# Performance work log

Hardware: AMD Instinct MI355X
Metric: run time of the kernel (lower is better)

## Reference

```python
"""Hybrid bidirectional encoder trunk (Hymba-style parallel head groups), run for two request batches with shared weights.

Each of DEPTH layers:
  h = RMSNorm(x)                                   (sandwich pre-norm)
  [u | v | q | k | vv] = h @ w_in                  (one combined input projection)
  group A (8 channel groups x 128): chunked gMLP spatial gating, gelu(u) * (W_s LN(gelu(v)) + b) over chunks of 128 positions
  group B (8 heads x 128): partial-rotary (first 32 dims, theta 5e5) dilated sliding-window attention, every head evaluated under
           (window, dilation) = (128,1), (512,4), (2048,16) with keys split evenly on both sides and gathered by stride;
           the three outputs are merged per position and head with weights proportional to their softmax denominators
  mix = concat(RMSNorm_A(out_A), RMSNorm_B(out_B)) @ w_o
  x = x + RMSNorm(mix)                             (sandwich post-norm)
  x = x + RMSNorm(SwiGLU(RMSNorm(x)))
Inputs: x_prompt (BATCH, SEQ, D_MODEL), x_sample (DEC_BATCH, DEC_SEQ, D_MODEL), per-layer weights stacked on a leading DEPTH axis.
Outputs: (y_prompt (BATCH, SEQ, D_MODEL), y_sample (DEC_BATCH, DEC_SEQ, D_MODEL)).
"""
import jax, jax.numpy as jnp
from jax import lax

D_MODEL = 2048
BATCH = 1
SEQ = 8192
DEPTH = 4
DEC_BATCH = 1
DEC_SEQ = 16384

HEAD_DIM = 128
N_GROUPS_A = 8
N_HEADS_B = 8
WIDTH_A = N_GROUPS_A * HEAD_DIM
WIDTH_B = N_HEADS_B * HEAD_DIM
MIX_WIDTH = WIDTH_A + WIDTH_B
PROJ_WIDTH = 2 * WIDTH_A + 3 * WIDTH_B
CHUNK = 128
DILATED_PATTERNS = ((128, 1), (512, 4), (2048, 16))
ROT_DIM = HEAD_DIM // 4
ROPE_THETA = 500000.0
D_FF = ((8 * D_MODEL + 3 * 256 - 1) // (3 * 256)) * 256
EPS = 1e-6
NEG_INF = -1e30


def rms_norm(x, gain):
    x32 = x.astype(jnp.float32)
    y = x32 * lax.rsqrt(jnp.mean(x32 * x32, axis=-1, keepdims=True) + EPS)
    return (y * gain.astype(jnp.float32)).astype(x.dtype)


def partial_rope(x):
    S = x.shape[1]
    half = ROT_DIM // 2
    inv_freq = ROPE_THETA ** (-jnp.arange(half, dtype=jnp.float32) / half)
    ang = jnp.arange(S, dtype=jnp.float32)[:, None] * inv_freq[None, :]
    cos = jnp.cos(ang)[None, :, None, :]
    sin = jnp.sin(ang)[None, :, None, :]
    xr = x[..., :ROT_DIM].astype(jnp.float32)
    x1, x2 = xr[..., :half], xr[..., half:]
    rot = jnp.concatenate([x1 * cos - x2 * sin, x2 * cos + x1 * sin], axis=-1)
    return jnp.concatenate([rot.astype(x.dtype), x[..., ROT_DIM:]], axis=-1)


def chunked_spatial_gating(u, v, v_gain, ws, bias):
    B, S, _ = u.shape
    u = jax.nn.gelu(u.astype(jnp.float32))
    v = jax.nn.gelu(v.astype(jnp.float32)).reshape(B, S // CHUNK, CHUNK, N_GROUPS_A, HEAD_DIM)
    mu = jnp.mean(v, axis=-1, keepdims=True)
    var = jnp.mean(jnp.square(v - mu), axis=-1, keepdims=True)
    v = (v - mu) * lax.rsqrt(var + EPS) * v_gain.astype(jnp.float32).reshape(N_GROUPS_A, HEAD_DIM)
    mixed = jnp.einsum('gts,bnsgc->bntgc', ws.astype(jnp.float32), v) + bias.astype(jnp.float32).T[:, :, None]
    return (u * mixed.reshape(B, S, WIDTH_A)).astype(v_gain.dtype)


def dilated_window_attention(q, k, v, window, dilation):
    B, S, H, Dh = q.shape
    R = window // (2 * dilation)
    L = S // dilation
    pad = (-L) % R
    Lp = L + pad
    nb = Lp // R

    def to_sub(t):
        return t.reshape(B, L, dilation, H, Dh).astype(jnp.float32)

    qs = jnp.pad(to_sub(q), ((0, 0), (0, pad), (0, 0), (0, 0), (0, 0)))
    ks = jnp.pad(to_sub(k), ((0, 0), (R, pad + R), (0, 0), (0, 0), (0, 0)))
    vs = jnp.pad(to_sub(v), ((0, 0), (R, pad + R), (0, 0), (0, 0), (0, 0)))
    qb = qs.reshape(B, nb, R, dilation, H, Dh)

    def neighbours(t):
        tb = t.reshape(B, nb + 2, R, dilation, H, Dh)
        return jnp.concatenate([tb[:, :-2], tb[:, 1:-1], tb[:, 2:]], axis=2)

    kb = neighbours(ks)
    vb = neighbours(vs)
    scores = jnp.einsum('bnqrhd,bnkrhd->bnrhqk', qb, kb) * (Dh ** -0.5)
    qi = jnp.arange(nb)[:, None] * R + jnp.arange(R)[None, :]
    kj = jnp.arange(nb)[:, None] * R - R + jnp.arange(3 * R)[None, :]
    valid = (jnp.abs(qi[:, :, None] - kj[:, None, :]) <= R) & (kj[:, None, :] >= 0) & (kj[:, None, :] < L)
    scores = jnp.where(valid[None, :, None, None], scores, NEG_INF)
    m = jnp.max(scores, axis=-1, keepdims=True)
    p = jnp.exp(scores - m)
    l = jnp.sum(p, axis=-1)
    o = jnp.einsum('bnrhqk,bnkrhd->bnqrhd', p, vb)
    l_t = l.transpose(0, 1, 4, 2, 3)
    o = o / l_t[..., None]
    lse = m[..., 0].transpose(0, 1, 4, 2, 3) + jnp.log(l_t)
    o = o.reshape(B, Lp, dilation, H, Dh)[:, :L].reshape(B, S, H, Dh)
    lse = lse.reshape(B, Lp, dilation, H)[:, :L].reshape(B, S, H)
    return o, lse


def dilated_mixture_attention(q, k, v):
    outs = []
    lses = []
    for window, dilation in DILATED_PATTERNS:
        o, lse = dilated_window_attention(q, k, v, window, dilation)
        outs.append(o)
        lses.append(lse)
    w = jax.nn.softmax(jnp.stack(lses, axis=0), axis=0)
    return jnp.sum(w[..., None] * jnp.stack(outs, axis=0), axis=0)


def encoder_layer(x, g_mix_pre, w_in, gmlp_v_gain, gmlp_ws, gmlp_bias, out_gain_a, out_gain_b,
                  w_o, g_mix_post, g_ffn_pre, w_gate, w_up, w_down, g_ffn_post):
    B, S, _ = x.shape
    h = rms_norm(x, g_mix_pre)
    proj = h @ w_in
    u, va, q, k, vv = jnp.split(proj, [WIDTH_A, 2 * WIDTH_A, 2 * WIDTH_A + WIDTH_B, 2 * WIDTH_A + 2 * WIDTH_B], axis=-1)
    a_out = chunked_spatial_gating(u, va, gmlp_v_gain, gmlp_ws, gmlp_bias)
    q = partial_rope(q.reshape(B, S, N_HEADS_B, HEAD_DIM))
    k = partial_rope(k.reshape(B, S, N_HEADS_B, HEAD_DIM))
    vv = vv.reshape(B, S, N_HEADS_B, HEAD_DIM)
    b_out = dilated_mixture_attention(q, k, vv).reshape(B, S, WIDTH_B).astype(x.dtype)
    merged = jnp.concatenate([rms_norm(a_out, out_gain_a), rms_norm(b_out, out_gain_b)], axis=-1)
    x = x + rms_norm(merged @ w_o, g_mix_post)
    h = rms_norm(x, g_ffn_pre)
    f = (jax.nn.silu(h @ w_gate) * (h @ w_up)) @ w_down
    return x + rms_norm(f, g_ffn_post)


def trunk(x, g_mix_pre, w_in, gmlp_v_gain, gmlp_ws, gmlp_bias, out_gain_a, out_gain_b,
          w_o, g_mix_post, g_ffn_pre, w_gate, w_up, w_down, g_ffn_post):
    for l in range(DEPTH):
        x = encoder_layer(x, g_mix_pre[l], w_in[l], gmlp_v_gain[l], gmlp_ws[l], gmlp_bias[l],
                          out_gain_a[l], out_gain_b[l], w_o[l], g_mix_post[l], g_ffn_pre[l],
                          w_gate[l], w_up[l], w_down[l], g_ffn_post[l])
    return x


def setup_inputs(seed: int = 0) -> dict:
    key = jax.random.key(seed)
    ks = jax.random.split(key, 20)
    f32 = jnp.float32

    def nrm(k, shape, scale):
        return jax.random.normal(k, shape, f32) * scale

    def gain(k, shape):
        return 1.0 + 0.05 * jax.random.normal(k, shape, f32)

    return {
        'x_prompt': jax.random.normal(ks[0], (BATCH, SEQ, D_MODEL), f32),
        'x_sample': jax.random.normal(ks[1], (DEC_BATCH, DEC_SEQ, D_MODEL), f32),
        'g_mix_pre': gain(ks[2], (DEPTH, D_MODEL)),
        'w_in': nrm(ks[3], (DEPTH, D_MODEL, PROJ_WIDTH), D_MODEL ** -0.5),
        'gmlp_v_gain': gain(ks[4], (DEPTH, WIDTH_A)),
        'gmlp_ws': nrm(ks[5], (DEPTH, N_GROUPS_A, CHUNK, CHUNK), CHUNK ** -0.5),
        'gmlp_bias': nrm(ks[6], (DEPTH, N_GROUPS_A, CHUNK), 0.02),
        'out_gain_a': gain(ks[7], (DEPTH, WIDTH_A)),
        'out_gain_b': gain(ks[8], (DEPTH, WIDTH_B)),
        'w_o': nrm(ks[9], (DEPTH, MIX_WIDTH, D_MODEL), MIX_WIDTH ** -0.5),
        'g_mix_post': gain(ks[10], (DEPTH, D_MODEL)),
        'g_ffn_pre': gain(ks[11], (DEPTH, D_MODEL)),
        'w_gate': nrm(ks[12], (DEPTH, D_MODEL, D_FF), D_MODEL ** -0.5),
        'w_up': nrm(ks[13], (DEPTH, D_MODEL, D_FF), D_MODEL ** -0.5),
        'w_down': nrm(ks[14], (DEPTH, D_FF, D_MODEL), D_FF ** -0.5),
        'g_ffn_post': gain(ks[15], (DEPTH, D_MODEL)),
    }


def reference(x_prompt, x_sample, g_mix_pre, w_in, gmlp_v_gain, gmlp_ws, gmlp_bias, out_gain_a, out_gain_b,
              w_o, g_mix_post, g_ffn_pre, w_gate, w_up, w_down, g_ffn_post):
    y_prompt = trunk(x_prompt, g_mix_pre, w_in, gmlp_v_gain, gmlp_ws, gmlp_bias, out_gain_a, out_gain_b,
                     w_o, g_mix_post, g_ffn_pre, w_gate, w_up, w_down, g_ffn_post)
    y_sample = trunk(x_sample, g_mix_pre, w_in, gmlp_v_gain, gmlp_ws, gmlp_bias, out_gain_a, out_gain_b,
                     w_o, g_mix_post, g_ffn_pre, w_gate, w_up, w_down, g_ffn_post)
    return (y_prompt, y_sample)
```

## Files before the change

kernel.hip:

```cpp
#include <hip/hip_runtime.h>
#include <hip/hip_cooperative_groups.h>
#include <cstdio>
#include <cstdint>
namespace cg = cooperative_groups;
#ifndef REP_GEMM
#define REP_GEMM 1
#endif
#ifndef REP_MIX
#define REP_MIX 1
#endif
#ifndef REP_ATT
#define REP_ATT 1
#endif
#ifndef REP_PRO
#define REP_PRO 1
#endif
__device__ __forceinline__ int fresh_lane() { int l; asm volatile("v_mbcnt_lo_u32_b32 %0, -1, 0\n\tv_mbcnt_hi_u32_b32 %0, -1, %0" : "=v"(l)); return l; }
__device__ __forceinline__ int fresh_tid(int wave_s) { return wave_s * 64 + fresh_lane(); }
namespace pg8 {
#define PG8_LAS __attribute__((address_space(3)))
typedef unsigned short bf16_t;
typedef short bf16x8 __attribute__((ext_vector_type(8)));
typedef float f32x4 __attribute__((ext_vector_type(4)));
typedef unsigned u32x4 __attribute__((ext_vector_type(4)));
// ... 178 lines not shown
    f32x4 acc[2][2][4][2];
#pragma unroll
    for (int a = 0; a < 2; ++a)
#pragma unroll
        for (int b = 0; b < 2; ++b)
#pragma unroll
            for (int m = 0; m < 4; ++m)
#pragma unroll
                for (int n = 0; n < 2; ++n) acc[a][b][m][n] = (f32x4){0.f, 0.f, 0.f, 0.f};
    bf16x8 At[4][2], B0[2][2], B1[2][2];
    const char* cA = (const char*)g.A + (size_t)cur.pm * tstep; const char* cB = (const char*)g.Bt + (size_t)cur.pn * tstep;
    S.a_ready(cur);
    if constexpr (SP2) {
        PG8_STAGE(PG8_SB(0, 0), cB, voffB); PG8_STAGE(PG8_SB(0, 1), cB + hstep, voffB); PG8_STAGE(PG8_SA(0, 0), cA, voffA); PG8_STAGE(PG8_SA(0, 1), cA + hstep, voffA);
        if (wr == 1) PG8_BAR;
        PG8_WAIT_V(2); PG8_BAR;
        PG8_STAGE(PG8_SB(1, 0), cB + kstep, voffB); PG8_STAGE(PG8_SA(1, 0), cA + kstep, voffA); PG8_STAGE(PG8_SB(1, 1), cB + hstep + kstep, voffB);
        PG8_WAIT_V(6); PG8_BAR;
    } else {
        PG8_STAGE(PG8_SB(0, 0), cB, voffB); PG8_STAGE(PG8_SA(0, 0), cA, voffA); PG8_STAGE(PG8_SB(0, 1), cB + hstep, voffB); PG8_STAGE(PG8_SA(0, 1), cA + hstep, voffA);
        if (wr == 1) PG8_BAR;
        PG8_WAIT_V(4); PG8_BAR;
        PG8_STAGE(PG8_SB(1, 0), cB + kstep, voffB); PG8_STAGE(PG8_SA(1, 0), cA + kstep, voffA); PG8_STAGE(PG8_SB(1, 1), cB + hstep + kstep, voffB);
        PG8_WAIT_V(6); PG8_BAR;
    }
    for (;;) {
        const bool has_next = S.next(ui + 1, nxt);
        const char* nA = has_next ? (const char*)g.A + (size_t)nxt.pm * tstep : cA; const char* nB = has_next ? (const char*)g.Bt + (size_t)nxt.pn * tstep : cB;
        for (int t = 0; t < nt; t += 2) {
            if constexpr (Epi::KSPLIT) { if (t == (nt >> 1)) E.mid(acc, ui, wr, fr); }
            const bool last = (t == nt - 2);
            const char* a1 = cA + (size_t)(t + 1) * kstep;
            const char* a2 = last ? nA : cA + (size_t)(t + 2) * kstep; const char* b2 = last ? nB : cB + (size_t)(t + 2) * kstep;
            const char* a3 = a2 + kstep; const char* b3 = b2 + kstep;
            if (last && has_next) S.a_ready(nxt);
            if constexpr (SP2) {
            PG8_LDB(B0, 0, 0); PG8_LDB(B1, 0, 1); PG8_SCHED; PG8_LDA(At, 0, 0); PG8_STAGE(PG8_SA(1, 1), a1 + hstep, voffA);
            PG8_WAIT_V(8); PG8_WAIT_L(0); PG8_BAR; PG8_MMA(0, 0, At, B0); PG8_MMA(0, 1, At, B1); PG8_BAR; PG8_SCHED;
            PG8_LDA(At, 0, 1); PG8_STAGE(PG8_SB(0, 0), b2, voffB); PG8_STAGE(PG8_SB(0, 1), b2 + hstep, voffB); PG8_STAGE(PG8_SA(0, 0), a2, voffA);
            PG8_WAIT_V(8); PG8_WAIT_L(0); PG8_BAR; PG8_MMA(1, 0, At, B0); PG8_MMA(1, 1, At, B1); PG8_BAR; PG8_SCHED;
            PG8_LDB(B0, 1, 0); PG8_LDB(B1, 1, 1); PG8_SCHED; PG8_LDA(At, 1, 0); PG8_STAGE(PG8_SA(0, 1), a2 + hstep, voffA);
            PG8_WAIT_V(8); PG8_WAIT_L(0); PG8_BAR; PG8_MMA(0, 0, At, B0); PG8_MMA(0, 1, At, B1); PG8_BAR; PG8_SCHED;
            PG8_LDA(At, 1, 1); PG8_STAGE(PG8_SB(1, 0), b3, voffB); PG8_STAGE(PG8_SB(1, 1), b3 + hstep, voffB); PG8_STAGE(PG8_SA(1, 0), a3, voffA);
            PG8_WAIT_V(8); PG8_WAIT_L(0); PG8_BAR; PG8_MMA(1, 0, At, B0); PG8_MMA(1, 1, At, B1); PG8_BAR; PG8_SCHED;
            } else {
            PG8_LDB(B0, 0, 0); PG8_SCHED; PG8_LDA(At, 0, 0); PG8_STAGE(PG8_SA(1, 1), a1 + hstep, voffA);
            PG8_WAIT_L(8); PG8_BAR; PG8_WAIT_L(0); PG8_MMA(0, 0, At, B0); PG8_BAR; PG8_SCHED;
            PG8_LDB(B1, 0, 1); PG8_STAGE(PG8_SB(0, 0), b2, voffB);
            PG8_BAR; PG8_WAIT_L(0); PG8_MMA(0, 1, At, B1); PG8_BAR;
            PG8_LDA(At, 0, 1); PG8_STAGE(PG8_SA(0, 0), a2, voffA);
            PG8_BAR; PG8_WAIT_L(0); PG8_MMA(1, 0, At, B0); PG8_BAR; PG8_SCHED;
            PG8_STAGE(PG8_SB(0, 1), b2 + hstep, voffB);
            PG8_WAIT_V(6); PG8_BAR; PG8_MMA(1, 1, At, B1); PG8_BAR;
            PG8_LDB(B0, 1, 0); PG8_SCHED; PG8_LDA(At, 1, 0); PG8_STAGE(PG8_SA(0, 1), a2 + hstep, voffA);
            PG8_WAIT_L(8); PG8_BAR; PG8_WAIT_L(0); PG8_MMA(0, 0, At, B0); PG8_BAR; PG8_SCHED;
            PG8_LDB(B1, 1, 1); PG8_STAGE(PG8_SB(1, 0), b3, voffB);
            PG8_BAR; PG8_WAIT_L(0); PG8_MMA(0, 1, At, B1); PG8_BAR;
            PG8_LDA(At, 1, 1); PG8_STAGE(PG8_SA(1, 0), a3, voffA);
            PG8_BAR; PG8_WAIT_L(0); PG8_MMA(1, 0, At, B0); PG8_BAR; PG8_SCHED;
            PG8_STAGE(PG8_SB(1, 1), b3 + hstep, voffB);
            PG8_WAIT_V(6); PG8_BAR; PG8_MMA(1, 1, At, B1); PG8_BAR;
            }
        }
        if constexpr (ALIGN_EPI) { if (wr == 0) PG8_BAR; }
        if constexpr (!Epi::AFTER_DRAIN) { if constexpr (Epi::KSPLIT) E.epi_ks(acc, cur, ui, wr, wc, fr, fq); else E(acc, cur, wr, wc, fr, fq); S.done(cur); }
        if (!has_next) break;
#pragma unroll
        for (int a = 0; a < 2; ++a)
#pragma unroll
            for (int b = 0; b < 2; ++b)
#pragma unroll
                for (int m = 0; m < 4; ++m)
#pragma unroll
                    for (int n = 0; n < 2; ++n) acc[a][b][m][n] = (f32x4){0.f, 0.f, 0.f, 0.f};
        cur = nxt; cA = nA; cB = nB; ++ui;
        if constexpr (Epi::KSPLIT) E.prep(cur, ui, tid);
        if constexpr (ALIGN_EPI) { if (wr == 1) PG8_BAR; }
    }
    PG8_WAIT_V(0);
    if constexpr (!ALIGN_EPI) { if (wr == 0) PG8_BAR; }
    PG8_BAR;
    if constexpr (Epi::AFTER_DRAIN) { E.fused(acc, cur, wr, wc, fr, fq, lds, wid, lane); S.done(cur); }
#undef PG8_SA
#undef PG8_SB
#undef PG8_STAGE
#undef PG8_LDA
#undef PG8_LDB
#undef PG8_MMA
#undef PG8_WAIT_V
#undef PG8_WAIT_L
#undef PG8_BAR
#undef PG8_SCHED
}
}
#define LAS __attribute__((address_space(3)))
typedef unsigned short bf16;
typedef float f32x4 __attribute__((ext_vector_type(4)));
typedef float f32x16 __attribute__((ext_vector_type(16)));
typedef short bf16x8 __attribute__((ext_vector_type(8)));
typedef short s16x4 __attribute__((ext_vector_type(4)));
typedef unsigned v4u __attribute__((ext_vector_type(4)));
typedef unsigned v2u __attribute__((ext_vector_type(2)));

constexpr int NWAVES = 8, NTHREADS = 512;
constexpr int T_P = 8192, T_S = 16384, T = T_P + T_S, D = 2048, PW = 5120, FF = 5632, DEPTH = 4;
constexpr int C_U = 0, C_VA = 1024, C_Q = 2048, C_K = 3072, C_V = 4096;
constexpr float EPS = 1e-6f;
constexpr float QSCALE = 0.08838834764831845f * 1.4426950408889634f;

constexpr size_t MiB = 1u << 20;
constexpr size_t WS_CTL = 0;
constexpr size_t WS_ROPE = 1 * MiB;
constexpr size_t WS_WSB = 3 * MiB;
constexpr size_t WS_SSA = 4 * MiB;
constexpr size_t WS_SSB = 5 * MiB;
constexpr size_t WS_SSM = 6 * MiB;
constexpr size_t WS_LSE = 9 * MiB;
constexpr size_t WS_WIN = 12 * MiB;
constexpr size_t WS_WO = 92 * MiB;
constexpr size_t WS_WGU = 124 * MiB;
constexpr size_t WS_WDN = 300 * MiB;
constexpr size_t WS_H = 388 * MiB;
constexpr size_t WS_R1 = 484 * MiB;
constexpr size_t WS_MIX = 748 * MiB;
constexpr size_t WS_X = 844 * MiB;
constexpr size_t WS_END = 940 * MiB;
constexpr int LDS_BYTES = 147456, MISC_OFF = 131072 + 12288;

__device__ __forceinline__ unsigned cvtpk(float lo, float hi) { unsigned r; asm volatile("v_cvt_pk_bf16_f32 %0, %1, %2" : "=v"(r) : "v"(lo), "v"(hi)); return r; }
__device__ __forceinline__ float bflo(unsigned w) { return __uint_as_float(w << 16); }
__device__ __forceinline__ float bfhi(unsigned w) { return __uint_as_float(w & 0xffff0000u); }
__device__ __forceinline__ float wave_sum(float v) {
#pragma unroll
    for (int o = 1; o < 64; o <<= 1) v += __shfl_xor(v, o);
    return v;
}

struct Args { const float* in[16]; float* out; unsigned char* ws; };

__device__ __forceinline__ void transpose_item(const float* W, int K, int N, bf16* WT, int mode, LAS float* scr, int item, int lane, const float* kscale = nullptr) {
    const int nblk = N / 32, kb = item / nblk, nb = item % nblk, k0 = 64 * kb, n0 = 32 * nb;
    const int drow0 = mode == 0 ? n0 : (256 * (n0 >> 7) + (n0 & 127) + (mode == 2 ? 128 : 0));
#pragma unroll 8
    for (int i = 0; i < 32; ++i) { const int kk = 2 * i + (lane >> 5); float w = W[(size_t)(k0 + kk) * N + n0 + (lane & 31)]; if (kscale) w *= kscale[k0 + kk]; scr[kk * 33 + (lane & 31)] = w; }
    asm volatile("s_waitcnt lgkmcnt(0)" ::: "memory");
    const int c = lane & 7;
#pragma unroll
    for (int j = 0; j < 4; ++j) { const int n = (lane >> 3) + 8 * j; const LAS float* s = scr + (8 * c) * 33 + n;
        v4u o; o.x = cvtpk(s[0 * 33], s[1 * 33]); o.y = cvtpk(s[2 * 33], s[3 * 33]); o.z = cvtpk(s[4 * 33], s[5 * 33]); o.w = cvtpk(s[6 * 33], s[7 * 33]);
        *(v4u*)(WT + (size_t)(drow0 + n) * K + k0 + 8 * c) = o; }
    asm volatile("s_waitcnt lgkmcnt(0)" ::: "memory");
}

__device__ __forceinline__ void prologue_phase(const Args& a, LAS unsigned char* lds, int gw, int NGW, int wave, int lane) {
    unsigned char* ws = a.ws;
    LAS float* scr = (LAS float*)(lds + wave * 16384);
    constexpr int I_IN = (D / 64) * (PW / 32), I_O = (D / 64) * (D / 32), I_G = (D / 64) * (FF / 32), I_D = (FF / 64) * (D / 32);
    constexpr int PER_L = I_IN + I_O + 2 * I_G + I_D;
    for (int it = gw; it < DEPTH * PER_L; it += NGW) {
        const int l = it / PER_L; int r = it % PER_L;
        if (r < I_IN) { transpose_item(a.in[3] + (size_t)l * D * PW, D, PW, (bf16*)(ws + WS_WIN) + (size_t)l * PW * D, 0, scr, r, lane); continue; } r -= I_IN;
        if (r < I_O) { const int kb_ = r / (D / 32);
            const float* ks = (kb_ < 16 ? a.in[7] + (size_t)l * 1024 : a.in[8] + (size_t)l * 1024 - 1024);
            transpose_item(a.in[9] + (size_t)l * D * D, D, D, (bf16*)(ws + WS_WO) + (size_t)l * D * D, 0, scr, r, lane, ks); continue; } r -= I_O;
        if (r < I_G) { transpose_item(a.in[12] + (size_t)l * D * FF, D, FF, (bf16*)(ws + WS_WGU) + (size_t)l * 2 * FF * D, 1, scr, r, lane); continue; } r -= I_G;
        if (r < I_G) { transpose_item(a.in[13] + (size_t)l * D * FF, D, FF, (bf16*)(ws + WS_WGU) + (size_t)l * 2 * FF * D, 2, scr, r, lane); continue; } r -= I_G;
        transpose_item(a.in[14] + (size_t)l * FF * D, FF, D, (bf16*)(ws + WS_WDN) + (size_t)l * D * FF, 0, scr, r, lane);
    }
    { const float* src = a.in[5]; bf16* dst = (bf16*)(ws + WS_WSB); const int n4 = DEPTH * 8 * 128 * 128 / 4;
      for (int i = gw * 64 + lane; i < n4; i += NGW * 64) { const f32x4 v = ((const f32x4*)src)[i]; v2u o; o.x = cvtpk(v[0], v[1]); o.y = cvtpk(v[2], v[3]); ((v2u*)dst)[i] = o; } }
    { float* tab = (float*)(ws + WS_ROPE);
      for (int i = gw * 64 + lane; i < 16384 * 16; i += NGW * 64) { const int pos = i >> 4, f = i & 15;
          const float inv = (float)pow(500000.0, -(double)f / 16.0); const float ang = (float)pos * inv;
          tab[pos * 32 + f] = (float)cos((double)ang); tab[pos * 32 + 16 + f] = (float)sin((double)ang); } }
}

template <bool FIRST, bool LAST>
__device__ __forceinline__ void resnorm_phase(const Args& a, const float* g_post, const float* g_next, int gw, int NGW, int lane) {
    unsigned char* ws = a.ws; bf16* X = (bf16*)(ws + WS_X); bf16* H = (bf16*)(ws + WS_H);
    const bf16* MIXb = (const bf16*)(ws + WS_MIX); const float* ssM = (const float*)(ws + WS_SSM);
    constexpr int R = FIRST ? 2 : 4;
    f32x4 gp[8], gn[8];
#pragma unroll
    for (int j = 0; j < 8; ++j) { gp[j] = FIRST ? (f32x4){0.f, 0.f, 0.f, 0.f} : ((const f32x4*)g_post)[lane + 64 * j]; gn[j] = LAST ? (f32x4){0.f, 0.f, 0.f, 0.f} : ((const f32x4*)g_next)[lane + 64 * j]; }
    for (int row0 = gw; row0 < T; row0 += R * NGW) {
        v2u xv[R][8], m[R][8]; f32x4 vin[FIRST ? R : 1][8]; float ssp[R];
#pragma unroll
        for (int q = 0; q < R; ++q) { const int row = row0 + q * NGW; if (row < T) {
            if (FIRST) {
                const f32x4* src = (const f32x4*)(row < T_P ? a.in[0] + (size_t)row * D : a.in[1] + (size_t)(row - T_P) * D);
#pragma unroll
                for (int j = 0; j < 8; ++j) vin[FIRST ? q : 0][j] = src[lane + 64 * j];
            } else {
                const v2u* xr = (const v2u*)(X + (size_t)row * D); const v2u* mp = (const v2u*)(MIXb + (size_t)row * D);
#pragma unroll
                for (int j = 0; j < 8; ++j) { xv[q][j] = xr[lane + 64 * j]; m[q][j] = mp[lane + 64 * j]; }
                ssp[q] = lane < 32 ? ssM[(size_t)row * 32 + lane] : 0.f;
            } } }
#pragma unroll
        for (int q = 0; q < R; ++q) { const int row = row0 + q * NGW; if (row < T) {
            f32x4 v[8];
            if (FIRST) {
#pragma unroll
                for (int j = 0; j < 8; ++j) v[j] = vin[FIRST ? q : 0][j];
            } else {
                const float rinv = 1.0f / sqrtf(wave_sum(ssp[q]) * (1.0f / D) + EPS);
#pragma unroll
                for (int j = 0; j < 8; ++j) {
                    v[j][0] = bflo(xv[q][j].x) + bflo(m[q][j].x) * rinv * gp[j][0]; v[j][1] = bfhi(xv[q][j].x) + bfhi(m[q][j].x) * rinv * gp[j][1];
                    v[j][2] = bflo(xv[q][j].y) + bflo(m[q][j].y) * rinv * gp[j][2]; v[j][3] = bfhi(xv[q][j].y) + bfhi(m[q][j].y) * rinv * gp[j][3]; }
            }
            if (LAST) {
                f32x4* yo = (f32x4*)(a.out + (size_t)row * D);
#pragma unroll
                for (int j = 0; j < 8; ++j) yo[lane + 64 * j] = v[j];
            } else {
                v2u* xo = (v2u*)(X + (size_t)row * D); v2u* ho = (v2u*)(H + (size_t)row * D); float s2 = 0.f;
#pragma unroll
                for (int j = 0; j < 8; ++j) { v2u o; o.x = cvtpk(v[j][0], v[j][1]); o.y = cvtpk(v[j][2], v[j][3]); xo[lane + 64 * j] = o;
                    s2 += (v[j][0] * v[j][0] + v[j][1] * v[j][1]) + (v[j][2] * v[j][2] + v[j][3] * v[j][3]); }
                const float r2 = 1.0f / sqrtf(wave_sum(s2) * (1.0f / D) + EPS);
#pragma unroll
                for (int j = 0; j < 8; ++j) { v2u o; o.x = cvtpk(v[j][0] * r2 * gn[j][0], v[j][1] * r2 * gn[j][1]); o.y = cvtpk(v[j][2] * r2 * gn[j][2], v[j][3] * r2 * gn[j][3]); ho[lane + 64 * j] = o; }
            } } }
    }
}

__device__ __forceinline__ void mnorm_phase(const Args& a, const float* gA, const float* gB, int gw, int NGW, int lane) {
    unsigned char* ws = a.ws; bf16* MG = (bf16*)(ws + WS_H); const float* ssA = (const float*)(ws + WS_SSA); const float* ssB = (const float*)(ws + WS_SSB);
    for (int row = gw; row < T; row += NGW) {
        float p = lane < 8 ? ssA[(size_t)lane * T + row] : (lane < 16 ? ssB[(size_t)(lane - 8) * T + row] : 0.f);
        p += __shfl_xor(p, 1); p += __shfl_xor(p, 2); p += __shfl_xor(p, 4);
        const float sa = __shfl(p, 0), sb = __shfl(p, 8);
        const float rA = 1.0f / sqrtf(sa * (1.0f / 1024.0f) + EPS), rB = 1.0f / sqrtf(sb * (1.0f / 1024.0f) + EPS);
        v4u* rp = (v4u*)(MG + (size_t)row * D);
#pragma unroll
        for (int j = 0; j < 4; ++j) {
            const int ch = lane + 64 * j; v4u w = rp[ch];
            const float r = j < 2 ? rA : rB; const float* g = (j < 2 ? gA : gB) + (ch & 127) * 8;
            const f32x4 g0 = *(const f32x4*)g, g1 = *(const f32x4*)(g + 4);
            v4u o; o.x = cvtpk(bflo(w.x) * r * g0[0], bfhi(w.x) * r * g0[1]); o.y = cvtpk(bflo(w.y) * r * g0[2], bfhi(w.y) * r * g0[3]);
            o.z = cvtpk(bflo(w.z) * r * g1[0], bfhi(w.z) * r * g1[1]); o.w = cvtpk(bflo(w.w) * r * g1[2], bfhi(w.w) * r * g1[3]);
            rp[ch] = o;
        }
    }
}

constexpr int GM_LDT = 136;
__device__ __forceinline__ void gmlp_item(const Args& a, int layer, int chunk, int g, LAS unsigned char* lds, int tid_in, int wave, int lane_in) {
    int tid = tid_in; asm volatile("" : "+v"(tid)); const int lane = tid & 63; (void)lane_in;
    unsigned char* ws = a.ws; const bf16* PROJ = (const bf16*)(ws + WS_R1); bf16* MG = (bf16*)(ws + WS_H);
    LAS bf16* Vt = (LAS bf16*)lds;
    LAS float* ssl = (LAS float*)(lds + (128 * GM_LDT + 64) * 2);
    const int R0 = chunk * 128;
    const int tq = wave & 3, chh = wave >> 2, hf = lane >> 5, l31 = lane & 31;
    const int t = 32 * tq + l31, row = R0 + t;
    bf16x8 bfr[8]; v2u uw[2][4];
    { const bf16* wsb = (const bf16*)(ws + WS_WSB) + ((size_t)(layer * 8 + g) * 128 + t) * 128 + 8 * hf;
#pragma unroll
      for (int ks = 0; ks < 8; ++ks) bfr[ks] = *(const bf16x8*)(wsb + 16 * ks);
      const bf16* up = PROJ + (size_t)row * PW + C_U + g * 128 + 64 * chh + 4 * hf;
#pragma unroll
      for (int cb = 0; cb < 2; ++cb)
#pragma unroll
          for (int g4 = 0; g4 < 4; ++g4) uw[cb][g4] = *(const v2u*)(up + 32 * cb + 8 * g4); }
    const float bias = a.in[6][(size_t)layer * 1024 + g * 128 + t];
    {
        const int s = tid >> 2, q = tid & 3;
        const v4u* vp = (const v4u*)(PROJ + (size_t)(R0 + s) * PW + C_VA + g * 128 + 32 * q);
        float x[32];
#pragma unroll
        for (int i = 0; i < 4; ++i) { const v4u w = vp[i]; x[8 * i + 0] = bflo(w.x); x[8 * i + 1] = bfhi(w.x); x[8 * i + 2] = bflo(w.y); x[8 * i + 3] = bfhi(w.y);
            x[8 * i + 4] = bflo(w.z); x[8 * i + 5] = bfhi(w.z); x[8 * i + 6] = bflo(w.w); x[8 * i + 7] = bfhi(w.w); }
        float sm = 0.f;
#pragma unroll
        for (int i = 0; i < 32; ++i) sm += x[i];
        sm += __shfl_xor(sm, 1); sm += __shfl_xor(sm, 2);
        const float mu = sm * (1.0f / 128.0f); float vq = 0.f;
#pragma unroll
        for (int i = 0; i < 32; ++i) { x[i] -= mu; vq += x[i] * x[i]; }
        vq += __shfl_xor(vq, 1); vq += __shfl_xor(vq, 2);
        const float rs = 1.0f / sqrtf(vq * (1.0f / 128.0f) + EPS);
        const f32x4* gn4 = (const f32x4*)(a.in[4] + (size_t)layer * 1024 + g * 128 + 32 * q);
        float gn[32];
#pragma unroll
        for (int i = 0; i < 8; ++i) { const f32x4 gv = gn4[i]; gn[4 * i] = gv[0]; gn[4 * i + 1] = gv[1]; gn[4 * i + 2] = gv[2]; gn[4 * i + 3] = gv[3]; }
#pragma unroll
        for (int i = 0; i < 32; i += 2) { const unsigned w = cvtpk(x[i] * rs * gn[i], x[i + 1] * rs * gn[i + 1]);
            Vt[(32 * q + i) * GM_LDT + 16 * q + s] = (bf16)(w & 0xffffu); Vt[(32 * q + i + 1) * GM_LDT + 16 * q + s] = (bf16)(w >> 16); }
    }
    __syncthreads();
    {
        f32x16 acc0, acc1;
#pragma unroll
        for (int i = 0; i < 16; ++i) { acc0[i] = 0.f; acc1[i] = 0.f; }
#pragma unroll
        for (int ks = 0; ks < 8; ++ks) {
            const bf16x8 a0 = *(const LAS bf16x8*)(Vt + (64 * chh + l31) * GM_LDT + 16 * (2 * chh) + 16 * ks + 8 * hf);
            const bf16x8 a1 = *(const LAS bf16x8*)(Vt + (64 * chh + 32 + l31) * GM_LDT + 16 * (2 * chh + 1) + 16 * ks + 8 * hf);
            acc0 = __builtin_amdgcn_mfma_f32_32x32x16_bf16(a0, bfr[ks], acc0, 0, 0, 0);
            acc1 = __builtin_amdgcn_mfma_f32_32x32x16_bf16(a1, bfr[ks], acc1, 0, 0, 0);
        }
        bf16* op = MG + (size_t)row * D + g * 128 + 64 * chh + 4 * hf;
        float ss = 0.f;
#pragma unroll
        for (int cb = 0; cb < 2; ++cb)
#pragma unroll
            for (int g4 = 0; g4 < 4; ++g4) {
                const v2u uwv = uw[cb][g4];
                float o0, o1, o2, o3;
                if (cb == 0) { o0 = bflo(uwv.x) * (acc0[4 * g4 + 0] + bias); o1 = bfhi(uwv.x) * (acc0[4 * g4 + 1] + bias); o2 = bflo(uwv.y) * (acc0[4 * g4 + 2] + bias); o3 = bfhi(uwv.y) * (acc0[4 * g4 + 3] + bias); }
                else         { o0 = bflo(uwv.x) * (acc1[4 * g4 + 0] + bias); o1 = bfhi(uwv.x) * (acc1[4 * g4 + 1] + bias); o2 = bflo(uwv.y) * (acc1[4 * g4 + 2] + bias); o3 = bfhi(uwv.y) * (acc1[4 * g4 + 3] + bias); }
                ss += (o0 * o0 + o1 * o1) + (o2 * o2 + o3 * o3);
                v2u ow; ow.x = cvtpk(o0, o1); ow.y = cvtpk(o2, o3);
                *(v2u*)(op + 32 * cb + 8 * g4) = ow;
            }
        ss += __shfl_xor(ss, 32);
        if (hf == 0) ssl[chh * 128 + t] = ss;
    }
    __syncthreads();
    if (tid < 128) ((float*)(ws + WS_SSA))[(size_t)g * T + R0 + tid] = ssl[tid] + ssl[128 + tid];
// ... 92 lines not shown
    const float inv = 1.0f / ltot;
    const int ql = r + dd * (J0 + l31) - P0;
    bf16* op = Oscr + (size_t)ql * 128 + 4 * hf;
#pragma unroll
    for (int db = 0; db < 4; ++db)
#pragma unroll
        for (int g4 = 0; g4 < 4; ++g4) { v2u w; w.x = cvtpk(O[db][4 * g4 + 0] * inv, O[db][4 * g4 + 1] * inv); w.y = cvtpk(O[db][4 * g4 + 2] * inv, O[db][4 * g4 + 3] * inv);
            *(v2u*)(op + 32 * db + 8 * g4) = w; }
    if (hf == 0) lse_scr[ql] = mrun + __builtin_amdgcn_logf(ltot);
}

__device__ __forceinline__ void attn_item(const Args& a, int h, int blk512, LAS unsigned char* lds, int tid_in, int wave, int lane_in) {
    int tid = tid_in; asm volatile("" : "+v"(tid)); int lane = tid & 63; (void)lane_in;
    unsigned char* ws = a.ws; const bf16* PROJ = (const bf16*)(ws + WS_R1); bf16* MG = (bf16*)(ws + WS_H);
    bf16* Oscr = (bf16*)(ws + WS_MIX) + (size_t)blockIdx.x * (3 * 512 * 128);
    float* lse = (float*)(ws + WS_LSE) + (size_t)blockIdx.x * (3 * 512);
    const int row0 = blk512 * 512;
    const int seq_base = row0 < T_P ? 0 : T_P, S = row0 < T_P ? T_P : T_S, P0 = row0 - seq_base;
    LAS unsigned char* vl = lds + wave * 16384;
#pragma unroll 1
    for (int p = 0; p < 3; ++p) {
        const int dd = p == 0 ? 1 : (p == 1 ? 4 : 16), tpr = 16 / dd, L = S / dd;
#pragma unroll 1
        for (int tt = 0; tt < 2; ++tt) {
            const int tau = wave + 8 * tt, r = tau / tpr, w = tau % tpr;
            attn_wave_tile(PROJ, seq_base, L, dd, r, P0 / dd + 32 * w, h, vl, Oscr + (size_t)p * 512 * 128, lse + p * 512, P0, lane, w % 5);
        }
    }
    __syncthreads();
    asm volatile("" : "+v"(lane));
    float* ssB = (float*)(ws + WS_SSB) + (size_t)h * T;
#pragma unroll 4
    for (int st = 0; st < 16; ++st) {
        const int pl = st * 32 + wave * 4 + (lane >> 4), ch = lane & 15;
        const float l0 = lse[pl], l1 = lse[512 + pl], l2 = lse[1024 + pl];
        const float mx = fmaxf(l0, fmaxf(l1, l2));
        float w0 = __builtin_amdgcn_exp2f(l0 - mx), w1 = __builtin_amdgcn_exp2f(l1 - mx), w2 = __builtin_amdgcn_exp2f(l2 - mx);
        const float iw = 1.0f / (w0 + w1 + w2); w0 *= iw; w1 *= iw; w2 *= iw;
        const v4u a0 = *(const v4u*)(Oscr + (size_t)pl * 128 + 8 * ch), a1 = *(const v4u*)(Oscr + (size_t)(512 + pl) * 128 + 8 * ch), a2 = *(const v4u*)(Oscr + (size_t)(1024 + pl) * 128 + 8 * ch);
        float o[8];
        o[0] = w0 * bflo(a0.x) + w1 * bflo(a1.x) + w2 * bflo(a2.x); o[1] = w0 * bfhi(a0.x) + w1 * bfhi(a1.x) + w2 * bfhi(a2.x);
        o[2] = w0 * bflo(a0.y) + w1 * bflo(a1.y) + w2 * bflo(a2.y); o[3] = w0 * bfhi(a0.y) + w1 * bfhi(a1.y) + w2 * bfhi(a2.y);
        o[4] = w0 * bflo(a0.z) + w1 * bflo(a1.z) + w2 * bflo(a2.z); o[5] = w0 * bfhi(a0.z) + w1 * bfhi(a1.z) + w2 * bfhi(a2.z);
        o[6] = w0 * bflo(a0.w) + w1 * bflo(a1.w) + w2 * bflo(a2.w); o[7] = w0 * bfhi(a0.w) + w1 * bfhi(a1.w) + w2 * bfhi(a2.w);
        float ss = 0.f;
#pragma unroll
        for (int i = 0; i < 8; ++i) ss += o[i] * o[i];
        ss += __shfl_xor(ss, 1); ss += __shfl_xor(ss, 2); ss += __shfl_xor(ss, 4); ss += __shfl_xor(ss, 8);
        v4u ow; ow.x = cvtpk(o[0], o[1]); ow.y = cvtpk(o[2], o[3]); ow.z = cvtpk(o[4], o[5]); ow.w = cvtpk(o[6], o[7]);
        *(v4u*)(MG + (size_t)(row0 + pl) * D + 1024 + h * 128 + 8 * ch) = ow;
        if (ch == 0) ssB[row0 + pl] = ss;
    }
    __syncthreads();
}

#define XB_TMO      128
#define XB_XCNT(j)  (256  + 64 * (j))
#define XB_XSUB(j)  (1280 + 64 * (j))
#define XB_XGEN(j)  (2304 + 64 * (j))
#define XB_TOP      3328
#define XB_TOPGEN   3392
#define XCD_BAR_WORDS 3456
#define XB_SPIN_CAP (1u << 18)

__device__ __forceinline__ unsigned xb_ld(unsigned* p)              { return __hip_atomic_load(p, __ATOMIC_RELAXED, __HIP_MEMORY_SCOPE_AGENT); }
__device__ __forceinline__ unsigned xb_add(unsigned* p, unsigned v) { return __hip_atomic_fetch_add(p, v, __ATOMIC_RELAXED, __HIP_MEMORY_SCOPE_AGENT); }
__device__ __forceinline__ unsigned xb_xcc_id() { return (unsigned)__builtin_amdgcn_s_getreg((3 << 11) | 20) & 0xFu; }
#define XB_SPIN(cond, bar) do { unsigned _sp = 0; while (cond) { __builtin_amdgcn_s_sleep(1); \
    if ((++_sp & 255u) == 0u) { if (xb_ld(&(bar)[XB_TMO])) break; if (_sp > XB_SPIN_CAP) { atomicAdd(&(bar)[XB_TMO], 1u); break; } } } } while (0)

struct XcdBarrier {
    unsigned* bar; unsigned x;
    volatile LAS unsigned* st;
};

__device__ __forceinline__ XcdBarrier xcd_barrier_post(unsigned* bar, volatile LAS unsigned* st, int wave_s) {
    XcdBarrier b; b.bar = bar; b.x = xb_xcc_id(); b.st = st;
    if (wave_s == 0 && fresh_lane() == 0) (void)xb_add(&bar[XB_XCNT(b.x)], 1u);
    return b;
}
__device__ __forceinline__ void xcd_barrier_complete(unsigned* bar, unsigned x, unsigned& nloc, unsigned& nx) {
    const unsigned G = gridDim.x * gridDim.y * gridDim.z;
    unsigned sum, cnt, mine, sp = 0u;
    for (;;) {
        sum = 0u; cnt = 0u; mine = 0u;
#pragma unroll
        for (unsigned j = 0; j < 16; ++j) { const unsigned c = xb_ld(&bar[XB_XCNT(j)]); sum += c; cnt += (c > 0u) ? 1u : 0u; mine = (j == x) ? c : mine; }
        if (sum == G) break;
        __builtin_amdgcn_s_sleep(1);
        if ((++sp & 255u) == 0u) { if (xb_ld(&bar[XB_TMO])) break; if (sp > XB_SPIN_CAP) { atomicAdd(&bar[XB_TMO], 1u); break; } }
    }
    nloc = mine > 0u ? mine : 1u; nx = cnt > 0u ? cnt : 1u;
}

__device__ __forceinline__ void xcd_barrier(const XcdBarrier& b, int wave_s) {
    asm volatile("s_waitcnt vmcnt(0)" ::: "memory");
    __syncthreads();
    if (wave_s == 0 && fresh_lane() == 0) {
        unsigned* bar = b.bar;
        __builtin_amdgcn_s_waitcnt(0);
        unsigned nloc = b.st[0], nx = b.st[1];
        if (nloc == 0u) { xcd_barrier_complete(bar, b.x, nloc, nx); b.st[0] = nloc; b.st[1] = nx; }
        const unsigned old = xb_add(&bar[XB_XSUB(b.x)], 1u);
        const unsigned gen = old / nloc;
        if (old + 1u == (gen + 1u) * nloc) {
            __builtin_amdgcn_fence(__ATOMIC_RELEASE, "agent");
            asm volatile("s_waitcnt vmcnt(0)" ::: "memory");
            const unsigned og = xb_add(&bar[XB_TOP], 1u);
            const unsigned tg = og / nx;
            if (og + 1u == (tg + 1u) * nx) xb_add(&bar[XB_TOPGEN], 1u);
            else XB_SPIN(xb_ld(&bar[XB_TOPGEN]) == tg, bar);
            __builtin_amdgcn_fence(__ATOMIC_ACQUIRE, "agent");
            xb_add(&bar[XB_XGEN(b.x)], 1u);
            asm volatile("s_waitcnt vmcnt(0)" ::: "memory");
        } else {
            XB_SPIN(xb_ld(&bar[XB_XGEN(b.x)]) == gen, bar);
            __builtin_amdgcn_fence(__ATOMIC_ACQUIRE, "agent");
            asm volatile("s_waitcnt vmcnt(0)" ::: "memory");
        }
    }
    __syncthreads();
}

__global__ void __launch_bounds__(NTHREADS, 2) fwd_megakernel(Args a) {
    extern __shared__ __attribute__((aligned(16))) unsigned char lds_raw[];
    LAS unsigned char* lds = (LAS unsigned char*)lds_raw;
    cg::grid_group grid = cg::this_grid();
#define PHASE_IDS() int tid = fresh_tid(wave_s); asm volatile("" : "+v"(tid)); const int lane = tid & 63, wave = __builtin_amdgcn_readfirstlane(tid >> 6); \
    int bid = blockIdx.x; asm volatile("" : "+s"(bid)); const int gw = bid * NWAVES + wave, NGW = G * NWAVES; (void)lane; (void)gw; (void)NGW;
    const int G = gridDim.x;
    const int wave_s = __builtin_amdgcn_readfirstlane(threadIdx.x >> 6);
    unsigned char* ws = a.ws;
    const float* rope = (const float*)(ws + WS_ROPE);
    {
        volatile LAS unsigned* misc0 = (volatile LAS unsigned*)(lds + MISC_OFF);
        if (threadIdx.x < 16) misc0[threadIdx.x] = 0u;
        if (blockIdx.x == 0) for (int i = threadIdx.x; i < 4096; i += NTHREADS) ((unsigned*)(ws + WS_CTL))[i] = 0u;
        __syncthreads();
    }

    for (int rep = 0; rep < REP_PRO; ++rep) { PHASE_IDS(); prologue_phase(a, lds, gw, NGW, wave, lane); }
    { PHASE_IDS(); resnorm_phase<true, false>(a, nullptr, a.in[2], gw, NGW, lane); }
    grid.sync();
    const XcdBarrier bar = xcd_barrier_post((unsigned*)(ws + WS_CTL), (volatile LAS unsigned*)(lds + MISC_OFF), wave_s);

#pragma unroll 1
    for (int l = 0; l < DEPTH; ++l) {
        {
            pg8::Gemm g{(const bf16*)(ws + WS_H), (const bf16*)(ws + WS_WIN) + (size_t)l * PW * D, T, PW, D};
            pg8::StaticOrder S; S.init(T, PW, G, (int)blockIdx.x);
            pg8::EpiProj E{(bf16*)(ws + WS_R1), rope, QSCALE};

            for (int rep = 0; rep < REP_GEMM; ++rep) { pg8::gemm_phase<pg8::EpiProj, pg8::StaticOrder, true, true>(lds, g, S, E, wave_s); }
        }
        xcd_barrier(bar, wave_s);
        {
            constexpr int N_ATT = 8 * (T / 512), N_GM = 8 * (T / 128);
            PHASE_IDS(); (void)bid;
            unsigned* qhead = (unsigned*)(ws + WS_CTL) + 3584 + 64 * l;
            volatile LAS int* slot = (volatile LAS int*)(lds + MISC_OFF + 64);
            if (tid == 0) *slot = (int)__hip_atomic_fetch_add(qhead, 1u, __ATOMIC_RELAXED, __HIP_MEMORY_SCOPE_AGENT);
            __syncthreads();
            int it = *slot;
            while (it < N_ATT + N_GM) {
                __syncthreads();
                if (tid == 0) *slot = (int)__hip_atomic_fetch_add(qhead, 1u, __ATOMIC_RELAXED, __HIP_MEMORY_SCOPE_AGENT);
                if (it < N_ATT) attn_item(a, it & 7, it >> 3, lds, tid, wave, lane);
                else { const int j = it - N_ATT; gmlp_item(a, l, j >> 3, j & 7, lds, tid, wave, lane); }
                __syncthreads();
                it = *slot;
            }
        }
        xcd_barrier(bar, wave_s);
        {
            pg8::Gemm g{(const bf16*)(ws + WS_H), (const bf16*)(ws + WS_WO) + (size_t)l * D * D, T, D, D};
            pg8::StaticOrder S; S.init(T, D, G, (int)blockIdx.x);
            pg8::EpiMixKS E{(bf16*)(ws + WS_MIX), (float*)(ws + WS_SSM), (const float*)(ws + WS_SSA), (const float*)(ws + WS_SSB), (LAS float*)(lds + 131072), T};
            for (int rep = 0; rep < REP_GEMM; ++rep) { pg8::gemm_phase<pg8::EpiMixKS, pg8::StaticOrder, true, true>(lds, g, S, E, wave_s); }
        }
        xcd_barrier(bar, wave_s);
        { PHASE_IDS(); resnorm_phase<false, false>(a, a.in[10] + (size_t)l * D, a.in[11] + (size_t)l * D, gw, NGW, lane); }
        xcd_barrier(bar, wave_s);
        {
            pg8::Gemm g{(const bf16*)(ws + WS_H), (const bf16*)(ws + WS_WGU) + (size_t)l * 2 * FF * D, T, 2 * FF, D};
            pg8::StaticOrder S; S.init(T, 2 * FF, G, (int)blockIdx.x);
            pg8::EpiGU E{(bf16*)(ws + WS_R1)};

            for (int rep = 0; rep < REP_GEMM; ++rep) { pg8::gemm_phase<pg8::EpiGU, pg8::StaticOrder, true, true>(lds, g, S, E, wave_s); }
        }
        xcd_barrier(bar, wave_s);
        {
            pg8::Gemm g{(const bf16*)(ws + WS_R1), (const bf16*)(ws + WS_WDN) + (size_t)l * D * FF, T, D, FF};
            pg8::StaticOrder S; S.init(T, D, G, (int)blockIdx.x);
            pg8::EpiMix E{(bf16*)(ws + WS_MIX), (float*)(ws + WS_SSM)};

            for (int rep = 0; rep < REP_GEMM; ++rep) { pg8::gemm_phase<pg8::EpiMix, pg8::StaticOrder, true, true>(lds, g, S, E, wave_s); }
        }
        xcd_barrier(bar, wave_s);
        if (l + 1 < DEPTH) { { PHASE_IDS(); resnorm_phase<false, false>(a, a.in[15] + (size_t)l * D, a.in[2] + (size_t)(l + 1) * D, gw, NGW, lane); } xcd_barrier(bar, wave_s); }
        else { PHASE_IDS(); resnorm_phase<false, true>(a, a.in[15] + (size_t)l * D, nullptr, gw, NGW, lane); }
    }
}

extern "C" void kernel_launch(void* const* d_in, const int* in_sizes, int n_in, void* d_out, int out_size, void* d_ws, size_t ws_size, hipStream_t stream) {
    static int grid = 0;
    if (grid == 0) {
        if (n_in != 16 || out_size != T * D || ws_size < WS_END) { fprintf(stderr, "kernel_launch: unexpected shapes (n_in %d, out %d, ws %zu); nothing launched\n", n_in, out_size, ws_size); grid = -1; return; }
        int dev = 0, cus = 0, per_cu = 0;
        hipGetDevice(&dev); hipDeviceGetAttribute(&cus, hipDeviceAttributeMultiprocessorCount, dev);
        if (hipFuncSetAttribute((const void*)fwd_megakernel, hipFuncAttributeMaxDynamicSharedMemorySize, LDS_BYTES) != hipSuccess) { fprintf(stderr, "kernel_launch: hipFuncSetAttribute failed\n"); grid = -1; return; }
        if (hipOccupancyMaxActiveBlocksPerMultiprocessor(&per_cu, (const void*)fwd_megakernel, NTHREADS, LDS_BYTES) != hipSuccess || per_cu < 1) { fprintf(stderr, "kernel_launch: occupancy query says %d\n", per_cu); per_cu = 1; }
        (void)hipGetLastError();
        grid = cus * (per_cu > 1 ? 1 : per_cu);
        if (grid <= 0) grid = 256;
    }
    if (grid < 0) return;
    Args a{};
    for (int i = 0; i < 16; ++i) a.in[i] = (const float*)d_in[i];
    a.out = (float*)d_out; a.ws = (unsigned char*)d_ws;
    void* args[] = {&a};
    hipError_t e = hipLaunchCooperativeKernel((const void*)fwd_megakernel, dim3(grid), dim3(NTHREADS), args, LDS_BYTES, stream);
    if (e != hipSuccess) fprintf(stderr, "kernel_launch: cooperative launch failed: %s (grid %d)\n", hipGetErrorString(e), grid);
}
```

Baseline: 10.22 ms.

## Convert next-layer weights in idle GEMM tail slots instead of up front

The prologue now transposes and converts only layer 0's weights. The remaining layers' fp32-to-bf16 transposes are split into two halves and done by workgroups that sit idle in the last wave of the input-projection and gate/up GEMMs of the previous layer. The conversion loop also processes two items per wave at once, with double LDS scratch, so more loads are in flight. This aims to hide conversion cost behind GEMM tail imbalance, at the risk of stretching those phases if the idle-slot estimate is wrong, and of higher register and LDS use.

```diff
diff --git a/kernel.hip b/kernel.hip
--- a/kernel.hip
+++ b/kernel.hip
@@ -354,21 +354,60 @@
     asm volatile("s_waitcnt lgkmcnt(0)" ::: "memory");
 }
 
+constexpr int CV_IN = (D / 64) * (PW / 32), CV_O = (D / 64) * (D / 32), CV_G = (D / 64) * (FF / 32), CV_D = (FF / 64) * (D / 32);
+constexpr int CV_PER_L = CV_IN + CV_O + 2 * CV_G + CV_D;
+constexpr int CV_WSTRIDE = 2 * 64 * 33 * 4;
+struct CvDesc { const float* W; bf16* WT; const float* ks; int K, N, k0, n0, drow0; };
+__device__ __forceinline__ CvDesc cv_desc(const Args& a, int l, int r) {
+    unsigned char* ws = a.ws; CvDesc d; int mode = 0; d.ks = nullptr;
+    if (r < CV_IN) { d.W = a.in[3] + (size_t)l * D * PW; d.K = D; d.N = PW; d.WT = (bf16*)(ws + WS_WIN) + (size_t)l * PW * D; }
+    else if ((r -= CV_IN) < CV_O) { d.W = a.in[9] + (size_t)l * D * D; d.K = D; d.N = D; d.WT = (bf16*)(ws + WS_WO) + (size_t)l * D * D;
+        const int kb_ = r / (D / 32); d.ks = (kb_ < 16 ? a.in[7] + (size_t)l * 1024 : a.in[8] + (size_t)l * 1024 - 1024); }
+    else if ((r -= CV_O) < CV_G) { d.W = a.in[12] + (size_t)l * D * FF; d.K = D; d.N = FF; d.WT = (bf16*)(ws + WS_WGU) + (size_t)l * 2 * FF * D; mode = 1; }
+    else if ((r -= CV_G) < CV_G) { d.W = a.in[13] + (size_t)l * D * FF; d.K = D; d.N = FF; d.WT = (bf16*)(ws + WS_WGU) + (size_t)l * 2 * FF * D; mode = 2; }
+    else { r -= CV_G; d.W = a.in[14] + (size_t)l * FF * D; d.K = FF; d.N = D; d.WT = (bf16*)(ws + WS_WDN) + (size_t)l * D * FF; }
+    const int nblk = d.N / 32, kb = r / nblk, nb = r % nblk; d.k0 = 64 * kb; d.n0 = 32 * nb;
+    d.drow0 = mode == 0 ? d.n0 : (256 * (d.n0 >> 7) + (d.n0 & 127) + (mode == 2 ? 128 : 0));
+    return d;
+}
+__device__ __forceinline__ void cv_load(const CvDesc& d, float (&r)[32], int lane) {
+#pragma unroll
+    for (int i = 0; i < 32; ++i) { const int kk = 2 * i + (lane >> 5); r[i] = d.W[(size_t)(d.k0 + kk) * d.N + d.n0 + (lane & 31)]; }
+}
+__device__ __forceinline__ void cv_lds(const CvDesc& d, const float (&r)[32], LAS float* scr, int lane) {
+#pragma unroll
+    for (int i = 0; i < 32; ++i) { const int kk = 2 * i + (lane >> 5); float w = r[i]; if (d.ks) w *= d.ks[d.k0 + kk]; scr[kk * 33 + (lane & 31)] = w; }
+}
+__device__ __forceinline__ void cv_store(const CvDesc& d, const LAS float* scr, int lane) {
+    const int c = lane & 7;
+#pragma unroll
+    for (int j = 0; j < 4; ++j) { const int n = (lane >> 3) + 8 * j; const LAS float* s = scr + (8 * c) * 33 + n;
+        v4u o; o.x = cvtpk(s[0 * 33], s[1 * 33]); o.y = cvtpk(s[2 * 33], s[3 * 33]); o.z = cvtpk(s[4 * 33], s[5 * 33]); o.w = cvtpk(s[6 * 33], s[7 * 33]);
+        *(v4u*)(d.WT + (size_t)(d.drow0 + n) * d.K + d.k0 + 8 * c) = o; }
+}
+__device__ __forceinline__ void convert_items(const Args& a, LAS unsigned char* lds, int l, int lo, int hi, int gwx, int NW, int wave, int lane) {
+    LAS float* scr0 = (LAS float*)(lds + wave * CV_WSTRIDE); LAS float* scr1 = scr0 + 64 * 33;
+    for (int it = lo + gwx; it < hi; it += 2 * NW) {
+        const bool two = it + NW < hi;
+        const CvDesc d0 = cv_desc(a, l, it), d1 = cv_desc(a, l, two ? it + NW : it);
+        float r0[32], r1[32];
+        cv_load(d0, r0, lane); if (two) cv_load(d1, r1, lane);
+        cv_lds(d0, r0, scr0, lane); if (two) cv_lds(d1, r1, scr1, lane);
+        asm volatile("s_waitcnt lgkmcnt(0)" ::: "memory");
+        cv_store(d0, scr0, lane); if (two) cv_store(d1, scr1, lane);
+        asm volatile("s_waitcnt lgkmcnt(0)" ::: "memory");
+    }
+}
+__device__ __forceinline__ void convert_in_idle_slot(const Args& a, LAS unsigned char* lds, int l_next, int part, int nwg, int G, int bid, int wave, int lane) {
+    const int first_idle = nwg % G;
+    const int nidle = first_idle ? G - first_idle : G;
+    if (first_idle && bid < first_idle) return;
+    const int half = CV_PER_L / 2;
+    convert_items(a, lds, l_next, part ? half : 0, part ? CV_PER_L : half, (bid - first_idle) * NWAVES + wave, nidle * NWAVES, wave, lane);
+}
 __device__ __forceinline__ void prologue_phase(const Args& a, LAS unsigned char* lds, int gw, int NGW, int wave, int lane) {
     unsigned char* ws = a.ws;
-    LAS float* scr = (LAS float*)(lds + wave * 16384);
-    constexpr int I_IN = (D / 64) * (PW / 32), I_O = (D / 64) * (D / 32), I_G = (D / 64) * (FF / 32), I_D = (FF / 64) * (D / 32);
-    constexpr int PER_L = I_IN + I_O + 2 * I_G + I_D;
-    for (int it = gw; it < DEPTH * PER_L; it += NGW) {
-        const int l = it / PER_L; int r = it % PER_L;
-        if (r < I_IN) { transpose_item(a.in[3] + (size_t)l * D * PW, D, PW, (bf16*)(ws + WS_WIN) + (size_t)l * PW * D, 0, scr, r, lane); continue; } r -= I_IN;
-        if (r < I_O) { const int kb_ = r / (D / 32);
-            const float* ks = (kb_ < 16 ? a.in[7] + (size_t)l * 1024 : a.in[8] + (size_t)l * 1024 - 1024);
-            transpose_item(a.in[9] + (size_t)l * D * D, D, D, (bf16*)(ws + WS_WO) + (size_t)l * D * D, 0, scr, r, lane, ks); continue; } r -= I_O;
-        if (r < I_G) { transpose_item(a.in[12] + (size_t)l * D * FF, D, FF, (bf16*)(ws + WS_WGU) + (size_t)l * 2 * FF * D, 1, scr, r, lane); continue; } r -= I_G;
-        if (r < I_G) { transpose_item(a.in[13] + (size_t)l * D * FF, D, FF, (bf16*)(ws + WS_WGU) + (size_t)l * 2 * FF * D, 2, scr, r, lane); continue; } r -= I_G;
-        transpose_item(a.in[14] + (size_t)l * FF * D, FF, D, (bf16*)(ws + WS_WDN) + (size_t)l * D * FF, 0, scr, r, lane);
-    }
+    convert_items(a, lds, 0, 0, CV_PER_L, gw, NGW, wave, lane);
     { const float* src = a.in[5]; bf16* dst = (bf16*)(ws + WS_WSB); const int n4 = DEPTH * 8 * 128 * 128 / 4;
       for (int i = gw * 64 + lane; i < n4; i += NGW * 64) { const f32x4 v = ((const f32x4*)src)[i]; v2u o; o.x = cvtpk(v[0], v[1]); o.y = cvtpk(v[2], v[3]); ((v2u*)dst)[i] = o; } }
     { float* tab = (float*)(ws + WS_ROPE);
@@ -767,6 +806,7 @@
             pg8::EpiProj E{(bf16*)(ws + WS_R1), rope, QSCALE};
 
             for (int rep = 0; rep < REP_GEMM; ++rep) { pg8::gemm_phase<pg8::EpiProj, pg8::StaticOrder, true, true>(lds, g, S, E, wave_s); }
+            if (l + 1 < DEPTH) { PHASE_IDS(); (void)gw; convert_in_idle_slot(a, lds, l + 1, 0, (T / 256) * (PW / 256), G, bid, wave, lane); }
         }
         xcd_barrier(bar, wave_s);
         {
@@ -802,6 +842,7 @@
             pg8::EpiGU E{(bf16*)(ws + WS_R1)};
 
             for (int rep = 0; rep < REP_GEMM; ++rep) { pg8::gemm_phase<pg8::EpiGU, pg8::StaticOrder, true, true>(lds, g, S, E, wave_s); }
+            if (l + 1 < DEPTH) { PHASE_IDS(); (void)gw; convert_in_idle_slot(a, lds, l + 1, 1, (T / 256) * (2 * FF / 256), G, bid, wave, lane); }
         }
         xcd_barrier(bar, wave_s);
         {
```

Measured after the change: 10.13 ms. No clear change (-0.9%).
